# Performance work log

Hardware: AMD Instinct MI355X
Metric: run time of the kernel (lower is better)

Reference implementation:

```python
"""Two-layer hybrid bidirectional encoder trunk.

Even layers: parallel head groups of (A) FNet-style 2-D Fourier mixing and (B) a
Conformer convolution module, sharing one combined input projection and one
output projection. Odd layers: (C) LFM2-style short gated convolution.
Every layer: macaron half-step SwiGLU FFN -> token mixer -> cross-attention into
256 memory tokens -> macaron half-step SwiGLU FFN, each sub-layer wrapped in
sandwich RMSNorm (pre-norm and post-norm, post-norm output added to residual).

Inputs : x (BATCH, SEQ, D_MODEL), mem (BATCH, MEM_LEN, D_MODEL), stacked weights.
Output : (BATCH, SEQ, D_MODEL).
"""
import jax, jax.numpy as jnp
from jax import lax

D_MODEL = 1024
BATCH = 8
SEQ = 2048
DEPTH = 2

MEM_LEN = 256
XA_HEADS = 4
XA_HEAD_DIM = D_MODEL // XA_HEADS
D_FF = 2816
FOURIER_WIDTH = D_MODEL // 2
FOURIER_GROUPS = 4
FOURIER_GC = FOURIER_WIDTH // FOURIER_GROUPS
CONV_WIDTH = D_MODEL // 2
CONV_GROUPS = 4
CONV_GC = CONV_WIDTH // CONV_GROUPS
CONFORMER_K = 31
EVEN_IN = FOURIER_WIDTH + 2 * CONV_WIDTH
EVEN_MIX = FOURIER_WIDTH + CONV_WIDTH
SHORT_WIDTH = D_MODEL
SHORT_K = 3
N_EVEN = (DEPTH + 1) // 2
N_ODD = DEPTH // 2
N_NORMS = 8
EPS = 1e-6
HALF = 0.5


def rms_norm(x, g):
    xf = x.astype(jnp.float32)
    y = xf * lax.rsqrt(jnp.mean(xf * xf, axis=-1, keepdims=True) + EPS)
    return (y * g.astype(jnp.float32)).astype(x.dtype)


def swiglu(x, w_gate, w_up, w_down):
    return (jax.nn.silu(x @ w_gate) * (x @ w_up)) @ w_down


def depthwise_conv(u, w):
    k = w.shape[0]
    pad = (k - 1) // 2
    return lax.conv_general_dilated(
        u, w[:, None, :].astype(u.dtype), window_strides=(1,),
        padding=((pad, k - 1 - pad),),
        dimension_numbers=("NWC", "WIO", "NWC"),
        feature_group_count=u.shape[-1])


def fourier_mix(u, w):
    b, s, _ = u.shape
    ug = u.reshape(b, s, FOURIER_GROUPS, FOURIER_GC).astype(jnp.float32)
    f = jnp.fft.fft2(ug, axes=(1, 3), norm="ortho").real.astype(u.dtype)
    y = jnp.einsum("bsgc,gcd->bsgd", f, w)
    return y.reshape(b, s, FOURIER_WIDTH)


def group_layer_norm(u, g, beta):
    b, s, _ = u.shape
    uf = u.reshape(b, s, CONV_GROUPS, CONV_GC).astype(jnp.float32)
    mu = jnp.mean(uf, axis=-1, keepdims=True)
    var = jnp.mean(jnp.square(uf - mu), axis=-1, keepdims=True)
    y = ((uf - mu) * lax.rsqrt(var + EPS)).reshape(b, s, CONV_WIDTH)
    return (y * g.astype(jnp.float32) + beta.astype(jnp.float32)).astype(u.dtype)


def even_mixer(h, w_in, fourier_w, dw_w, dw_b, gn_g, gn_b, w_out):
    z = h @ w_in
    u_f = z[..., :FOURIER_WIDTH]
    u_val = z[..., FOURIER_WIDTH:FOURIER_WIDTH + CONV_WIDTH]
    u_gate = z[..., FOURIER_WIDTH + CONV_WIDTH:]
    y_a = fourier_mix(u_f, fourier_w)
    c = u_val * jax.nn.sigmoid(u_gate)
    c = depthwise_conv(c, dw_w) + dw_b
    y_b = jax.nn.silu(group_layer_norm(c, gn_g, gn_b))
    return jnp.concatenate([y_a, y_b], axis=-1) @ w_out


def odd_mixer(h, w_in, conv_w, w_out):
    z = h @ w_in
    b_gate, c_gate, v = jnp.split(z, 3, axis=-1)
    y = b_gate * depthwise_conv(c_gate * v, conv_w)
    return y @ w_out


def cross_attention(h, m, wq, wkv, wo):
    b, s, _ = h.shape
    q = (h @ wq).reshape(b, s, XA_HEADS, XA_HEAD_DIM)
    kv = m @ wkv
    k, v = jnp.split(kv, 2, axis=-1)
    k = k.reshape(b, MEM_LEN, XA_HEADS, XA_HEAD_DIM)
    v = v.reshape(b, MEM_LEN, XA_HEADS, XA_HEAD_DIM)
    scores = jnp.einsum("bshd,bmhd->bhsm", q.astype(jnp.float32),
                        k.astype(jnp.float32)) * (XA_HEAD_DIM ** -0.5)
    p = jax.nn.softmax(scores, axis=-1).astype(h.dtype)
    o = jnp.einsum("bhsm,bmhd->bshd", p, v).reshape(b, s, D_MODEL)
    return o @ wo


def setup_inputs(seed: int = 0) -> dict:
    key = jax.random.key(seed)
    ks = jax.random.split(key, 24)
    f32 = jnp.float32

    def nrm(k, shape, fan_in):
        return jax.random.normal(k, shape, f32) * (fan_in ** -0.5)

    def gain(k, shape):
        return 1.0 + 0.05 * jax.random.normal(k, shape, f32)

    def bias(k, shape):
        return 0.02 * jax.random.normal(k, shape, f32)

    return {
        "x": jax.random.normal(ks[0], (BATCH, SEQ, D_MODEL), f32),
        "mem": jax.random.normal(ks[1], (BATCH, MEM_LEN, D_MODEL), f32),
        "norm_g": gain(ks[2], (DEPTH, N_NORMS, D_MODEL)),
        "mem_norm_g": gain(ks[3], (DEPTH, D_MODEL)),
        "ffn_w_gate": nrm(ks[4], (DEPTH, 2, D_MODEL, D_FF), D_MODEL),
        "ffn_w_up": nrm(ks[5], (DEPTH, 2, D_MODEL, D_FF), D_MODEL),
        "ffn_w_down": nrm(ks[6], (DEPTH, 2, D_FF, D_MODEL), D_FF),
        "xa_wq": nrm(ks[7], (DEPTH, D_MODEL, D_MODEL), D_MODEL),
        "xa_wkv": nrm(ks[8], (DEPTH, D_MODEL, 2 * D_MODEL), D_MODEL),
        "xa_wo": nrm(ks[9], (DEPTH, D_MODEL, D_MODEL), D_MODEL),
        "ev_w_in": nrm(ks[10], (N_EVEN, D_MODEL, EVEN_IN), D_MODEL),
        "ev_fourier_w": nrm(ks[11], (N_EVEN, FOURIER_GROUPS, FOURIER_GC, FOURIER_GC), FOURIER_GC),
        "ev_dw_w": nrm(ks[12], (N_EVEN, CONFORMER_K, CONV_WIDTH), CONFORMER_K),
        "ev_dw_b": bias(ks[13], (N_EVEN, CONV_WIDTH)),
        "ev_gn_g": gain(ks[14], (N_EVEN, CONV_WIDTH)),
        "ev_gn_b": bias(ks[15], (N_EVEN, CONV_WIDTH)),
        "ev_w_out": nrm(ks[16], (N_EVEN, EVEN_MIX, D_MODEL), EVEN_MIX),
        "od_w_in": nrm(ks[17], (N_ODD, D_MODEL, 3 * SHORT_WIDTH), D_MODEL),
        "od_conv_w": nrm(ks[18], (N_ODD, SHORT_K, SHORT_WIDTH), SHORT_K),
        "od_w_out": nrm(ks[19], (N_ODD, SHORT_WIDTH, D_MODEL), SHORT_WIDTH),
    }


def reference(x, mem, norm_g, mem_norm_g, ffn_w_gate, ffn_w_up, ffn_w_down,
              xa_wq, xa_wkv, xa_wo, ev_w_in, ev_fourier_w, ev_dw_w, ev_dw_b,
              ev_gn_g, ev_gn_b, ev_w_out, od_w_in, od_conv_w, od_w_out):
    for l in range(DEPTH):
        g = norm_g[l]
        h = swiglu(rms_norm(x, g[0]), ffn_w_gate[l, 0], ffn_w_up[l, 0], ffn_w_down[l, 0])
        x = x + HALF * rms_norm(h, g[1])
        h = rms_norm(x, g[2])
        i = l // 2
        if l % 2 == 0:
            h = even_mixer(h, ev_w_in[i], ev_fourier_w[i], ev_dw_w[i], ev_dw_b[i],
                           ev_gn_g[i], ev_gn_b[i], ev_w_out[i])
        else:
            h = odd_mixer(h, od_w_in[i], od_conv_w[i], od_w_out[i])
        x = x + rms_norm(h, g[3])
        m = rms_norm(mem, mem_norm_g[l])
        h = cross_attention(rms_norm(x, g[4]), m, xa_wq[l], xa_wkv[l], xa_wo[l])
        x = x + rms_norm(h, g[5])
        h = swiglu(rms_norm(x, g[6]), ffn_w_gate[l, 1], ffn_w_up[l, 1], ffn_w_down[l, 1])
        x = x + HALF * rms_norm(h, g[7])
    return x
```

## Files before the change

kernel.hip:

```cpp
#include <hip/hip_runtime.h>
#include <hip/hip_cooperative_groups.h>
#include <cstdio>
#include <cstdint>
namespace cg = cooperative_groups;
namespace pg8 {
#define PG8_LAS __attribute__((address_space(3)))
typedef unsigned short bf16_t;
typedef short bf16x8 __attribute__((ext_vector_type(8)));
typedef float f32x4 __attribute__((ext_vector_type(4)));
typedef unsigned u32x4 __attribute__((ext_vector_type(4)));
constexpr int BM = 256, BK = 64, HALF = 128, HTB = HALF * BK * 2  , STAGE_BYTES = 8 * HTB, NXCD = 8, WGM = 8;

__host__ __device__ __forceinline__ int lds_byte(int r, int c) { const int st = (r >> 4) * 2 + (c >> 5), rr = r & 15, cc = c & 31, ob = rr * 64 + cc * 2; return st * 1024 + (ob ^ (((ob >> 9) & 1) << 5)); }
__host__ __device__ __forceinline__ void stage_rc(int b, int& R, int& C) { const int st = b / 1024, sb = b % 1024, swz = sb ^ (((sb >> 9) & 1) << 5); R = (st >> 1) * 16 + swz / 64; C = (st & 1) * 32 + (swz % 64) / 2; }
__host__ __device__ __forceinline__ int perm32(int rho) { const int n = rho >> 4, i = rho & 15; return 8 * (i >> 2) + 4 * n + (i & 3); }

struct Unit { int pm, pn; };
struct Gemm { const bf16_t* A; const bf16_t* Bt; int M, N, K, a_mod; };

struct StaticOrder {
    int nM, nN, nwg, G, c;
    __host__ __device__ void init(int M, int N, int G_, int c_) { nM = M / BM; nN = N / BM; nwg = nM * nN; G = G_; c = c_; }
    __host__ __device__ bool next(int i, Unit& u) const {
        const long L = (long)i * G + c; if (L >= nwg) return false;
        int wgid = (int)L; { const int q = nwg / NXCD, r = nwg % NXCD, xcd = wgid % NXCD, off = wgid / NXCD; wgid = (xcd < r ? xcd * (q + 1) : r * (q + 1) + (xcd - r) * q) + off; }
        const int nig = WGM * nN, gid = wgid / nig, fm = gid * WGM, gsz = (nM - fm) < WGM ? (nM - fm) : WGM;
        u.pm = fm + ((wgid % nig) % gsz); u.pn = (wgid % nig) / gsz; return true;
    }
    __device__ __forceinline__ void a_ready(const Unit&) const {}
    __device__ __forceinline__ void done(const Unit&) const {}
};

__device__ __forceinline__ unsigned cvt_pk_bf16(float lo, float hi) { unsigned r; asm volatile("v_cvt_pk_bf16_f32 %0, %1, %2" : "=v"(r) : "v"(lo), "v"(hi)); return r; }
typedef float f32x2 __attribute__((ext_vector_type(2)));
typedef float f32x2 __attribute__((ext_vector_type(2)));
constexpr float NORM_EPS = 1e-6f;
__device__ __forceinline__ float rstd_of(float ss) { return __builtin_amdgcn_rsqf(ss * (1.0f / 1024.0f) + NORM_EPS); }
__device__ __forceinline__ float fast_sigmoid(float v) { return __builtin_amdgcn_rcpf(1.0f + __expf(-v)); }
__device__ __forceinline__ const char* aptr(const Gemm& g, const Unit& u) { return (const char*)g.A + (size_t)(u.pm % g.a_mod) * ((size_t)BM * g.K * 2); }
__device__ __forceinline__ const char* bptr(const Gemm& g, const Unit& u) { return (const char*)g.Bt + (size_t)((u.pm / g.a_mod) * (g.N / BM) + u.pn) * ((size_t)BM * g.K * 2); }

struct EpiG {
    static constexpr bool PERM = true, AFTER_DRAIN = false;
    int mode, act; bf16_t* O; int ldc; const float* ss; float* ssout; int cdiv; long cbatch; int rdiv; long rsplit;
    __device__ __forceinline__ void operator()(const f32x4 (&acc)[2][2][4][2], const Unit& u, int wr, int wc, int fr, int fq) const {
        const int row0 = u.pm * BM + wr * 64 + fr;
        if (mode == 0 || mode == 2) {
            const int col0 = u.pn * BM + wc * 32 + 8 * fq;
#pragma unroll
            for (int ai = 0; ai < 2; ++ai)
#pragma unroll
                for (int m = 0; m < 4; ++m) {
                    const int row = row0 + ai * HALF + m * 16;
                    const float rs = ss ? rstd_of(ss[row]) : 1.0f;
                    float sq = 0.f;
                    bf16_t* rowp = O + (size_t)row * ldc + col0;
#pragma unroll
                    for (int bj = 0; bj < 2; ++bj) {
                        f32x4 v0 = acc[ai][bj][m][0] * rs, v1 = acc[ai][bj][m][1] * rs;
                        sq += (v0[0] * v0[0] + v0[1] * v0[1]) + (v0[2] * v0[2] + v0[3] * v0[3]) + (v1[0] * v1[0] + v1[1] * v1[1]) + (v1[2] * v1[2] + v1[3] * v1[3]);
                        u32x4 w; w.x = cvt_pk_bf16(v0[0], v0[1]); w.y = cvt_pk_bf16(v0[2], v0[3]); w.z = cvt_pk_bf16(v1[0], v1[1]); w.w = cvt_pk_bf16(v1[2], v1[3]);
                        *(u32x4*)(rowp + bj * HALF) = w;
                    }
                    if (mode == 2) { sq += __shfl_xor(sq, 16); sq += __shfl_xor(sq, 32); if (fq == 0) ssout[(size_t)row * 16 + u.pn * 4 + wc] = sq; }
                }
        } else if (mode == 1) {
            const int col0 = u.pn * HALF + wc * 32 + 8 * fq;
#pragma unroll
            for (int ai = 0; ai < 2; ++ai)
#pragma unroll
                for (int m = 0; m < 4; ++m) {
                    const int row = row0 + ai * HALF + m * 16;
                    const float rs = ss ? rstd_of(ss[row]) : 1.0f;
                    float o[8];
#pragma unroll
                    for (int n = 0; n < 2; ++n)
#pragma unroll
                        for (int j = 0; j < 4; ++j) {
                            const float a = acc[ai][0][m][n][j] * rs, b = acc[ai][1][m][n][j] * rs;
                            float r;
                            if (act == 0) r = a * fast_sigmoid(a) * b; else if (act == 1) r = a * fast_sigmoid(b); else r = a * b;
                            o[n * 4 + j] = r;
                        }
                    u32x4 w; w.x = cvt_pk_bf16(o[0], o[1]); w.y = cvt_pk_bf16(o[2], o[3]); w.z = cvt_pk_bf16(o[4], o[5]); w.w = cvt_pk_bf16(o[6], o[7]);
                    *(u32x4*)(O + (size_t)row * ldc + col0) = w;
                }
        } else {
            bf16_t* base = O + (size_t)(u.pn / cdiv) * cbatch + (size_t)(u.pn % cdiv) * BM + (size_t)(u.pm / rdiv) * rsplit + (size_t)(u.pm % rdiv) * BM * ldc;
            const int tok0 = u.pn * BM + wc * 32 + 8 * fq;
            f32x4 rsv[2][2];
#pragma unroll
            for (int bj = 0; bj < 2; ++bj)
#pragma unroll
                for (int n = 0; n < 2; ++n) { const f32x4 s4 = *(const f32x4*)(ss + tok0 + bj * HALF + 4 * n);
                    rsv[bj][n] = (f32x4){rstd_of(s4[0]), rstd_of(s4[1]), rstd_of(s4[2]), rstd_of(s4[3])}; }
#pragma unroll
            for (int ai = 0; ai < 2; ++ai)
#pragma unroll
                for (int m = 0; m < 4; ++m) {
                    const int rl = wr * 64 + fr + ai * HALF + m * 16;
                    bf16_t* rowp = base + (size_t)rl * ldc + wc * 32 + 8 * fq;
#pragma unroll
                    for (int bj = 0; bj < 2; ++bj) {
                        const f32x4 v0 = acc[ai][bj][m][0] * rsv[bj][0], v1 = acc[ai][bj][m][1] * rsv[bj][1];
                        u32x4 w; w.x = cvt_pk_bf16(v0[0], v0[1]); w.y = cvt_pk_bf16(v0[2], v0[3]); w.z = cvt_pk_bf16(v1[0], v1[1]); w.w = cvt_pk_bf16(v1[2], v1[3]);
                        *(u32x4*)(rowp + bj * HALF) = w;
                    }
                }
        }
    }
};
template <class Epi, class Sched, bool ALIGN_EPI = false, bool SP2 = false>
__device__ __forceinline__ void gemm_phase(PG8_LAS unsigned char* lds, const Gemm g, const Sched& S, const Epi& E) {
    int tid = threadIdx.x; asm volatile("" : "+v"(tid)); const int wid = __builtin_amdgcn_readfirstlane(tid >> 6), lane = tid & 63, wr = wid >> 2, wc = wid & 3, fr = lane & 15, fq = lane >> 4;
    const int K = g.K, nt = K / BK;
    unsigned voffA[2], voffB[2];
#pragma unroll
    for (int i = 0; i < 2; ++i) { int R, C; stage_rc(tid * 16 + i * 8192, R, C); const int Rb = Epi::PERM ? ((R & ~31) + perm32(R & 31)) : R;
        voffA[i] = (unsigned)(R * K + C) * 2u; voffB[i] = (unsigned)(Rb * K + C) * 2u; }
    const size_t kstep = (size_t)(BK * 2);
    const size_t hstep = (size_t)HALF * K * 2;
    const unsigned ldsw = (unsigned)wid * 1024u;
    const int aoff = lds_byte(wr * 64 + fr, fq * 8), boff = lds_byte(wc * 32 + fr, fq * 8);
#define PG8_SA(b, h) (((b) * 2 + (h)) * HTB)
#define PG8_SB(b, h) ((4 + (b) * 2 + (h)) * HTB)
#define PG8_STAGE(bufoff, gbase, voff) do { _Pragma("unroll") for (int _i = 0; _i < 2; ++_i) \
        __builtin_amdgcn_global_load_lds((const unsigned*)((const char*)(gbase) + (voff)[_i]), (PG8_LAS unsigned*)(lds + (bufoff) + ldsw + _i * 8192), 16, 0, 0); } while (0)
#define PG8_LDA(dst, b, h) do { _Pragma("unroll") for (int m = 0; m < 4; ++m) _Pragma("unroll") for (int k = 0; k < 2; ++k) dst[m][k] = *(const PG8_LAS bf16x8*)(lds + PG8_SA(b, h) + aoff + m * 2048 + k * 1024); } while (0)
#define PG8_LDB(dst, b, h) do { _Pragma("unroll") for (int n = 0; n < 2; ++n) _Pragma("unroll") for (int k = 0; k < 2; ++k) dst[n][k] = *(const PG8_LAS bf16x8*)(lds + PG8_SB(b, h) + boff + n * 2048 + k * 1024); } while (0)
#define PG8_MMA(ai, bj, At, Bt) do { __builtin_amdgcn_s_setprio(1); _Pragma("unroll") for (int m = 0; m < 4; ++m) _Pragma("unroll") for (int n = 0; n < 2; ++n) _Pragma("unroll") for (int k = 0; k < 2; ++k) \
        acc[ai][bj][m][n] = __builtin_amdgcn_mfma_f32_16x16x32_bf16(Bt[n][k], At[m][k], acc[ai][bj][m][n], 0, 0, 0); __builtin_amdgcn_s_setprio(0); } while (0)
#define PG8_WAIT_V(n) asm volatile("s_waitcnt vmcnt(" #n ")" ::: "memory")
#define PG8_WAIT_L(n) asm volatile("s_waitcnt lgkmcnt(" #n ")" ::: "memory")
#define PG8_BAR __builtin_amdgcn_s_barrier()
#define PG8_SCHED __builtin_amdgcn_sched_barrier(0)
    Unit cur, nxt; int ui = 0;
    if (!S.next(0, cur)) return;
    f32x4 acc[2][2][4][2];
#pragma unroll
    for (int a = 0; a < 2; ++a)
#pragma unroll
        for (int b = 0; b < 2; ++b)
#pragma unroll
            for (int m = 0; m < 4; ++m)
#pragma unroll
                for (int n = 0; n < 2; ++n) acc[a][b][m][n] = (f32x4){0.f, 0.f, 0.f, 0.f};
    bf16x8 At[4][2], B0[2][2], B1[2][2];
    const char* cA = aptr(g, cur); const char* cB = bptr(g, cur);
    S.a_ready(cur);
    if constexpr (SP2) {
        PG8_STAGE(PG8_SB(0, 0), cB, voffB); PG8_STAGE(PG8_SB(0, 1), cB + hstep, voffB); PG8_STAGE(PG8_SA(0, 0), cA, voffA); PG8_STAGE(PG8_SA(0, 1), cA + hstep, voffA);
        if (wr == 1) PG8_BAR;
        PG8_WAIT_V(2); PG8_BAR;
        PG8_STAGE(PG8_SB(1, 0), cB + kstep, voffB); PG8_STAGE(PG8_SA(1, 0), cA + kstep, voffA); PG8_STAGE(PG8_SB(1, 1), cB + hstep + kstep, voffB);
        PG8_WAIT_V(6); PG8_BAR;
    } else {
        PG8_STAGE(PG8_SB(0, 0), cB, voffB); PG8_STAGE(PG8_SA(0, 0), cA, voffA); PG8_STAGE(PG8_SB(0, 1), cB + hstep, voffB); PG8_STAGE(PG8_SA(0, 1), cA + hstep, voffA);
        if (wr == 1) PG8_BAR;
        PG8_WAIT_V(4); PG8_BAR;
        PG8_STAGE(PG8_SB(1, 0), cB + kstep, voffB); PG8_STAGE(PG8_SA(1, 0), cA + kstep, voffA); PG8_STAGE(PG8_SB(1, 1), cB + hstep + kstep, voffB);
        PG8_WAIT_V(6); PG8_BAR;
    }
    for (;;) {
        const bool has_next = S.next(ui + 1, nxt);
        const char* nA = has_next ? aptr(g, nxt) : cA; const char* nB = has_next ? bptr(g, nxt) : cB;
        for (int t = 0; t < nt; t += 2) {
            const bool last = (t == nt - 2);
            const char* a1 = cA + (size_t)(t + 1) * kstep;
            const char* a2 = last ? nA : cA + (size_t)(t + 2) * kstep; const char* b2 = last ? nB : cB + (size_t)(t + 2) * kstep;
            const char* a3 = a2 + kstep; const char* b3 = b2 + kstep;
            if (last && has_next) S.a_ready(nxt);
            if constexpr (SP2) {
            PG8_LDB(B0, 0, 0); PG8_LDB(B1, 0, 1); PG8_SCHED; PG8_LDA(At, 0, 0); PG8_STAGE(PG8_SA(1, 1), a1 + hstep, voffA);
            PG8_WAIT_V(8); PG8_WAIT_L(0); PG8_BAR; PG8_MMA(0, 0, At, B0); PG8_MMA(0, 1, At, B1); PG8_BAR; PG8_SCHED;
            PG8_LDA(At, 0, 1); PG8_STAGE(PG8_SB(0, 0), b2, voffB); PG8_STAGE(PG8_SB(0, 1), b2 + hstep, voffB); PG8_STAGE(PG8_SA(0, 0), a2, voffA);
            PG8_WAIT_V(8); PG8_WAIT_L(0); PG8_BAR; PG8_MMA(1, 0, At, B0); PG8_MMA(1, 1, At, B1); PG8_BAR; PG8_SCHED;
            PG8_LDB(B0, 1, 0); PG8_LDB(B1, 1, 1); PG8_SCHED; PG8_LDA(At, 1, 0); PG8_STAGE(PG8_SA(0, 1), a2 + hstep, voffA);
            PG8_WAIT_V(8); PG8_WAIT_L(0); PG8_BAR; PG8_MMA(0, 0, At, B0); PG8_MMA(0, 1, At, B1); PG8_BAR; PG8_SCHED;
            PG8_LDA(At, 1, 1); PG8_STAGE(PG8_SB(1, 0), b3, voffB); PG8_STAGE(PG8_SB(1, 1), b3 + hstep, voffB); PG8_STAGE(PG8_SA(1, 0), a3, voffA);
            PG8_WAIT_V(8); PG8_WAIT_L(0); PG8_BAR; PG8_MMA(1, 0, At, B0); PG8_MMA(1, 1, At, B1); PG8_BAR; PG8_SCHED;
            } else {
            PG8_LDB(B0, 0, 0); PG8_SCHED; PG8_LDA(At, 0, 0); PG8_STAGE(PG8_SA(1, 1), a1 + hstep, voffA);
            PG8_WAIT_L(8); PG8_BAR; PG8_WAIT_L(0); PG8_MMA(0, 0, At, B0); PG8_BAR; PG8_SCHED;
            PG8_LDB(B1, 0, 1); PG8_STAGE(PG8_SB(0, 0), b2, voffB);
            PG8_BAR; PG8_WAIT_L(0); PG8_MMA(0, 1, At, B1); PG8_BAR;
            PG8_LDA(At, 0, 1); PG8_STAGE(PG8_SA(0, 0), a2, voffA);
            PG8_BAR; PG8_WAIT_L(0); PG8_MMA(1, 0, At, B0); PG8_BAR; PG8_SCHED;
            PG8_STAGE(PG8_SB(0, 1), b2 + hstep, voffB);
            PG8_WAIT_V(6); PG8_BAR; PG8_MMA(1, 1, At, B1); PG8_BAR;
            PG8_LDB(B0, 1, 0); PG8_SCHED; PG8_LDA(At, 1, 0); PG8_STAGE(PG8_SA(0, 1), a2 + hstep, voffA);
            PG8_WAIT_L(8); PG8_BAR; PG8_WAIT_L(0); PG8_MMA(0, 0, At, B0); PG8_BAR; PG8_SCHED;
            PG8_LDB(B1, 1, 1); PG8_STAGE(PG8_SB(1, 0), b3, voffB);
            PG8_BAR; PG8_WAIT_L(0); PG8_MMA(0, 1, At, B1); PG8_BAR;
            PG8_LDA(At, 1, 1); PG8_STAGE(PG8_SA(1, 0), a3, voffA);
            PG8_BAR; PG8_WAIT_L(0); PG8_MMA(1, 0, At, B0); PG8_BAR; PG8_SCHED;
            PG8_STAGE(PG8_SB(1, 1), b3 + hstep, voffB);
            PG8_WAIT_V(6); PG8_BAR; PG8_MMA(1, 1, At, B1); PG8_BAR;
            }
        }
        if constexpr (ALIGN_EPI) { if (wr == 0) PG8_BAR; }
        if constexpr (!Epi::AFTER_DRAIN) { E(acc, cur, wr, wc, fr, fq); S.done(cur); }
        if (!has_next) break;
#pragma unroll
        for (int a = 0; a < 2; ++a)
#pragma unroll
            for (int b = 0; b < 2; ++b)
#pragma unroll
                for (int m = 0; m < 4; ++m)
#pragma unroll
                    for (int n = 0; n < 2; ++n) acc[a][b][m][n] = (f32x4){0.f, 0.f, 0.f, 0.f};
        cur = nxt; cA = nA; cB = nB; ++ui;
        if constexpr (ALIGN_EPI) { if (wr == 1) PG8_BAR; }
    }
    PG8_WAIT_V(0);
    if constexpr (!ALIGN_EPI) { if (wr == 0) PG8_BAR; }
    PG8_BAR;
    if constexpr (Epi::AFTER_DRAIN) { E.fused(acc, cur, wr, wc, fr, fq, lds, wid, lane); S.done(cur); }
#undef PG8_SA
#undef PG8_SB
#undef PG8_STAGE
#undef PG8_LDA
#undef PG8_LDB
#undef PG8_MMA
#undef PG8_WAIT_V
#undef PG8_WAIT_L
#undef PG8_BAR
#undef PG8_SCHED
}
}

#ifndef MK_PER_PHASE
#define MK_PER_PHASE 0
#endif
using pg8::bf16_t; using pg8::bf16x8; using pg8::f32x4; using pg8::u32x4;
typedef short s16x4 __attribute__((ext_vector_type(4)));
typedef unsigned u32x2 __attribute__((ext_vector_type(2)));
#define LAS __attribute__((address_space(3)))
constexpr int NWAVES = 8, NTHR = 512;
constexpr int T = 16384, D = 1024, FF = 2816, SEQ = 2048, NB = 8, MEMT = 2048;
constexpr size_t MiB = 1u << 20;
constexpr size_t WS_SSX = 0, WS_SSM = 131072, WS_G = 262144, WS_SSH = 1u << 20;
constexpr size_t WS_MEMB = 2 * MiB, WS_KV = 6 * MiB, WS_W = 22 * MiB;
constexpr size_t WS_WQ = 88 * MiB, WS_WINF = 104 * MiB, WS_WINVG = 106 * MiB, WS_WOUTEV = 108 * MiB, WS_WINCV = 110 * MiB, WS_WINB = 114 * MiB, WS_WOUTOD = 116 * MiB, WS_CMAT = 118 * MiB;
constexpr size_t WS_XB = 134 * MiB, WS_AR = 166 * MiB, WS_END = 254 * MiB;
constexpr int LDS_BYTES = 147456, TAB_OFF = 131072;
constexpr int NPHASE = 29;

struct Args { const float* in[20]; float* out; unsigned char* ws; int ph_lo, ph_hi; };

__device__ __forceinline__ float wave_sum(float v) {
#pragma unroll
    for (int o = 1; o < 64; o <<= 1) v += __shfl_xor(v, o);
    return v;
}
__device__ __forceinline__ unsigned pk2(float lo, float hi) { return pg8::cvt_pk_bf16(lo, hi); }
__device__ __forceinline__ float bf_lo(unsigned w) { return __uint_as_float(w << 16); }
__device__ __forceinline__ float bf_hi(unsigned w) { return __uint_as_float(w & 0xffff0000u); }

__device__ __forceinline__ void tr_item(const float* W, int ld, int K, int nsrc, bf16_t* WT, int drow, const float* gain, float scale, float* scr, int kb, int lane) {
    const int k0 = 64 * kb;
#pragma unroll 8
    for (int i = 0; i < 32; ++i) { const int kk = 2 * i + (lane >> 5); const float gsc = gain ? gain[k0 + kk] * scale : scale;
        scr[kk * 33 + (lane & 31)] = W[(size_t)(k0 + kk) * ld + nsrc + (lane & 31)] * gsc; }
    asm volatile("s_waitcnt lgkmcnt(0)" ::: "memory");
    const int c = lane & 7;
#pragma unroll
    for (int j = 0; j < 4; ++j) { const int n = (lane >> 3) + 8 * j; const float* s = scr + (8 * c) * 33 + n;
        u32x4 o; o.x = pk2(s[0 * 33], s[1 * 33]); o.y = pk2(s[2 * 33], s[3 * 33]); o.z = pk2(s[4 * 33], s[5 * 33]); o.w = pk2(s[6 * 33], s[7 * 33]);
        *(u32x4*)(WT + (size_t)(drow + n) * K + k0 + 8 * c) = o; }
    asm volatile("s_waitcnt lgkmcnt(0)" ::: "memory");
}

__device__ __forceinline__ void row_to_bf16_ss(const float* xrow, bf16_t* orow, float* ssp, int lane) {
    float s = 0.f;
#pragma unroll
    for (int j = 0; j < 4; ++j) { const f32x4 v = *(const f32x4*)(xrow + 256 * j + 4 * lane);
        s += (v[0] * v[0] + v[1] * v[1]) + (v[2] * v[2] + v[3] * v[3]);
        u32x2 o; o.x = pk2(v[0], v[1]); o.y = pk2(v[2], v[3]); *(u32x2*)(orow + 256 * j + 4 * lane) = o; }
    s = wave_sum(s);
    if (lane == 0) *ssp = s;
}

__device__ __forceinline__ void resid_phase(const float* xin, float* xout, bf16_t* hxb, float* SSH, float* SSX, const float* g, float alpha, int gw, int NGW, int lane) {
    for (int row = gw; row < T; row += NGW) {
        const float rs = pg8::rstd_of(wave_sum(lane < 16 ? SSH[(size_t)row * 16 + lane] : 0.f)) * alpha;
        float s = 0.f;
#pragma unroll
        for (int j = 0; j < 4; ++j) {
            const size_t off = (size_t)row * D + 256 * j + 4 * lane;
            const u32x2 hw = *(const u32x2*)(hxb + off);
            const f32x4 xv = *(const f32x4*)(xin + off);
            const f32x4 gv = *(const f32x4*)(g + 256 * j + 4 * lane);
            f32x4 o;
            o[0] = xv[0] + bf_lo(hw.x) * rs * gv[0]; o[1] = xv[1] + bf_hi(hw.x) * rs * gv[1];
            o[2] = xv[2] + bf_lo(hw.y) * rs * gv[2]; o[3] = xv[3] + bf_hi(hw.y) * rs * gv[3];
            s += (o[0] * o[0] + o[1] * o[1]) + (o[2] * o[2] + o[3] * o[3]);
            *(f32x4*)(xout + off) = o;
            u32x2 ob; ob.x = pk2(o[0], o[1]); ob.y = pk2(o[2], o[3]); *(u32x2*)(hxb + off) = ob;
        }
        s = wave_sum(s);
        if (lane == 0) SSX[row] = s;
    }
}

__device__ __forceinline__ void attn_phase(const bf16_t* Q, const bf16_t* Kb, const bf16_t* Vt, bf16_t* O, int G, int bid, int wave, int lane) {
    const int fr = lane & 15, fq = lane >> 4;
    for (int unit = bid; unit < 256; unit += G) {
        const int b = unit >> 5, h = (unit >> 3) & 3, qb = unit & 7;
        const int row0 = b * SEQ + qb * 256 + wave * 32;
        f32x4 S[2][16];
#pragma unroll
        for (int qt = 0; qt < 2; ++qt)
#pragma unroll
            for (int mt = 0; mt < 16; ++mt) S[qt][mt] = (f32x4){0.f, 0.f, 0.f, 0.f};
        const bf16_t* qp = Q + (size_t)(row0 + fr) * D + h * 256 + fq * 8;
        const bf16_t* kp = Kb + (size_t)(b * 256 + fr) * D + h * 256 + fq * 8;
#pragma unroll 1
        for (int ks = 0; ks < 8; ++ks) {
            const bf16x8 q0 = *(const bf16x8*)(qp + ks * 32), q1 = *(const bf16x8*)(qp + 16 * D + ks * 32);
#pragma unroll
            for (int mt = 0; mt < 16; ++mt) {
                const bf16x8 kf = *(const bf16x8*)(kp + (size_t)mt * 16 * D + ks * 32);
                S[0][mt] = __builtin_amdgcn_mfma_f32_16x16x32_bf16(kf, q0, S[0][mt], 0, 0, 0);
                S[1][mt] = __builtin_amdgcn_mfma_f32_16x16x32_bf16(kf, q1, S[1][mt], 0, 0, 0);
            }
        }
        float inv[2]; bf16x8 pf[2][8];
#pragma unroll
        for (int qt = 0; qt < 2; ++qt) {
            float mx = -3.0e38f;
#pragma unroll
            for (int mt = 0; mt < 16; ++mt)
#pragma unroll
                for (int r = 0; r < 4; ++r) mx = fmaxf(mx, S[qt][mt][r]);
            mx = fmaxf(mx, __shfl_xor(mx, 16)); mx = fmaxf(mx, __shfl_xor(mx, 32));
            float sum = 0.f;
#pragma unroll
            for (int mt = 0; mt < 16; ++mt)
#pragma unroll
                for (int r = 0; r < 4; ++r) { const float e = __expf(S[qt][mt][r] - mx); S[qt][mt][r] = e; sum += e; }
            sum += __shfl_xor(sum, 16); sum += __shfl_xor(sum, 32);
            inv[qt] = 1.0f / sum;
#pragma unroll
            for (int kc = 0; kc < 8; ++kc) {
                u32x4 w; w.x = pk2(S[qt][2 * kc][0], S[qt][2 * kc][1]); w.y = pk2(S[qt][2 * kc][2], S[qt][2 * kc][3]);
                w.z = pk2(S[qt][2 * kc + 1][0], S[qt][2 * kc + 1][1]); w.w = pk2(S[qt][2 * kc + 1][2], S[qt][2 * kc + 1][3]);
                pf[qt][kc] = __builtin_bit_cast(bf16x8, w);
            }
        }
        const bf16_t* vp = Vt + (size_t)(h * 256 + fr) * MEMT + b * 256 + 4 * fq;
        bf16_t* op = O + (size_t)(row0 + fr) * D + h * 256 + 4 * fq;
#pragma unroll 2
        for (int dt = 0; dt < 16; ++dt) {
            f32x4 o0 = (f32x4){0.f, 0.f, 0.f, 0.f}, o1 = (f32x4){0.f, 0.f, 0.f, 0.f};
#pragma unroll
            for (int kc = 0; kc < 8; ++kc) {
                const u32x2 lo = *(const u32x2*)(vp + (size_t)dt * 16 * MEMT + kc * 32), hi = *(const u32x2*)(vp + (size_t)dt * 16 * MEMT + kc * 32 + 16);
                u32x4 w; w.x = lo.x; w.y = lo.y; w.z = hi.x; w.w = hi.y;
                const bf16x8 vf = __builtin_bit_cast(bf16x8, w);
                o0 = __builtin_amdgcn_mfma_f32_16x16x32_bf16(vf, pf[0][kc], o0, 0, 0, 0);
                o1 = __builtin_amdgcn_mfma_f32_16x16x32_bf16(vf, pf[1][kc], o1, 0, 0, 0);
            }
            u32x2 w0, w1; w0.x = pk2(o0[0] * inv[0], o0[1] * inv[0]); w0.y = pk2(o0[2] * inv[0], o0[3] * inv[0]);
            w1.x = pk2(o1[0] * inv[1], o1[1] * inv[1]); w1.y = pk2(o1[2] * inv[1], o1[3] * inv[1]);
            *(u32x2*)(op + dt * 16) = w0; *(u32x2*)(op + 16 * D + dt * 16) = w1;
        }
    }
}

__device__ __forceinline__ void convln_phase(const bf16_t* C, bf16_t* Ycat, const float* dww, const float* dwb, const float* gng, const float* gnb, float* lds, int first, int nblk, int bid, int tid) {
    if (bid < first) return;
    const int wave = tid >> 6, lane = tid & 63;
    float* Cin = lds;
    float* Cout = lds + 94 * 128;
    for (int it = bid - first; it < 1024; it += nblk) {
        const int g = it & 3, sc = (it >> 2) & 31, b = it >> 7, s0 = sc * 64;
        for (int ch = tid; ch < 94 * 16; ch += NTHR) {
            const int r = ch >> 4, c8 = (ch & 15) * 8, s = s0 - 15 + r;
            f32x4 a = (f32x4){0.f, 0.f, 0.f, 0.f}, bb = a;
            if (s >= 0 && s < SEQ) { const u32x4 w = *(const u32x4*)(C + (size_t)(b * SEQ + s) * 512 + g * 128 + c8);
                a = (f32x4){bf_lo(w.x), bf_hi(w.x), bf_lo(w.y), bf_hi(w.y)}; bb = (f32x4){bf_lo(w.z), bf_hi(w.z), bf_lo(w.w), bf_hi(w.w)}; }
            *(f32x4*)(Cin + r * 128 + c8) = a; *(f32x4*)(Cin + r * 128 + c8 + 4) = bb;
        }
        __syncthreads();
        {
            const int ch = tid & 127, rg = tid >> 7;
            float w[31];
#pragma unroll
            for (int k = 0; k < 31; ++k) w[k] = dww[k * 512 + g * 128 + ch];
            const float bias = dwb[g * 128 + ch];
            float acc[16];
#pragma unroll
            for (int r = 0; r < 16; ++r) acc[r] = bias;
#pragma unroll
            for (int i = 0; i < 46; ++i) {
                const float v = Cin[(rg * 16 + i) * 128 + ch];
#pragma unroll
                for (int r = 0; r < 16; ++r) { if (i - r >= 0 && i - r < 31) acc[r] += v * w[i - r]; }
            }
#pragma unroll
            for (int r = 0; r < 16; ++r) Cout[(rg * 16 + r) * 128 + ch] = acc[r];
        }
        __syncthreads();
        {
            const float g0 = gng[g * 128 + 2 * lane], g1 = gng[g * 128 + 2 * lane + 1], b0 = gnb[g * 128 + 2 * lane], b1 = gnb[g * 128 + 2 * lane + 1];
#pragma unroll
            for (int rr = 0; rr < 8; ++rr) {
                const int r = wave * 8 + rr;
                const float v0 = Cout[r * 128 + 2 * lane], v1 = Cout[r * 128 + 2 * lane + 1];
                const float mu = wave_sum(v0 + v1) * (1.0f / 128.0f);
                const float d0 = v0 - mu, d1 = v1 - mu;
                const float var = wave_sum(d0 * d0 + d1 * d1) * (1.0f / 128.0f);
                const float rs = __builtin_amdgcn_rsqf(var + 1e-6f);
                float y0 = d0 * rs * g0 + b0, y1 = d1 * rs * g1 + b1;
                y0 = y0 * pg8::fast_sigmoid(y0); y1 = y1 * pg8::fast_sigmoid(y1);
                *(unsigned*)(Ycat + (size_t)(b * SEQ + s0 + r) * D + 512 + g * 128 + 2 * lane) = pk2(y0, y1);
            }
        }
        __syncthreads();
    }
}

__device__ __forceinline__ void conv3_phase(const bf16_t* CV, bf16_t* BG, const float* cw, int gw, int NGW, int lane) {
    for (int row = gw; row < T; row += NGW) {
        const int s = row & (SEQ - 1);
#pragma unroll
        for (int hlf = 0; hlf < 2; ++hlf) {
            const int c0 = hlf * 512 + 8 * lane;
            const size_t off = (size_t)row * D + c0;
            const u32x4 z = (u32x4){0u, 0u, 0u, 0u};
            const u32x4 cm = (s > 0) ? *(const u32x4*)(CV + off - D) : z;
            const u32x4 cc = *(const u32x4*)(CV + off);
            const u32x4 cp = (s < SEQ - 1) ? *(const u32x4*)(CV + off + D) : z;
            const u32x4 bg = *(const u32x4*)(BG + off);
            const f32x4 w0a = *(const f32x4*)(cw + c0), w0b = *(const f32x4*)(cw + c0 + 4);
            const f32x4 w1a = *(const f32x4*)(cw + D + c0), w1b = *(const f32x4*)(cw + D + c0 + 4);
            const f32x4 w2a = *(const f32x4*)(cw + 2 * D + c0), w2b = *(const f32x4*)(cw + 2 * D + c0 + 4);
            u32x4 ow;
#pragma unroll
            for (int j = 0; j < 4; ++j) {
                const float w00 = (j < 2) ? w0a[2 * j] : w0b[2 * j - 4], w01 = (j < 2) ? w0a[2 * j + 1] : w0b[2 * j - 3];
                const float w10 = (j < 2) ? w1a[2 * j] : w1b[2 * j - 4], w11 = (j < 2) ? w1a[2 * j + 1] : w1b[2 * j - 3];
                const float w20 = (j < 2) ? w2a[2 * j] : w2b[2 * j - 4], w21 = (j < 2) ? w2a[2 * j + 1] : w2b[2 * j - 3];
                const float y0 = bf_lo(bg[j]) * (w00 * bf_lo(cm[j]) + w10 * bf_lo(cc[j]) + w20 * bf_lo(cp[j]));
                const float y1 = bf_hi(bg[j]) * (w01 * bf_hi(cm[j]) + w11 * bf_hi(cc[j]) + w21 * bf_hi(cp[j]));
                ow[j] = pk2(y0, y1);
            }
            *(u32x4*)(BG + off) = ow;
        }
    }
}

__device__ __forceinline__ void fold_phase(const float* Win  , const float* Gm, const float* gain, bf16_t* WINF, float* lds, int G, int bid, int tid) {
    float* Gs = lds;
    float* Ws = lds + 16384;
    for (int it = bid; it < 128; it += G) {
        const int cs = it >> 6, g = (it >> 4) & 3, kb = it & 15, k0 = 64 * kb;
        const float* gsrc = Gm + (size_t)(g * 2 + cs) * 16384;
        for (int i = tid; i < 4096; i += NTHR) *(f32x4*)(Gs + 4 * i) = *(const f32x4*)(gsrc + 4 * i);
        for (int i = tid; i < 64 * 32; i += NTHR) { const int kk = i >> 5, c4 = (i & 31) * 4;
            f32x4 v = *(const f32x4*)(Win + (size_t)(k0 + kk) * 1536 + g * 128 + c4); v = v * gain[k0 + kk];
            *(f32x4*)(Ws + kk * 132 + c4) = v; }
        __syncthreads();
        const int d = tid & 127, kg = tid >> 7;
        float acc[16];
#pragma unroll
        for (int kk = 0; kk < 16; ++kk) acc[kk] = 0.f;
        for (int c = 0; c < 128; c += 4) {
            const float g0 = Gs[(c + 0) * 128 + d], g1 = Gs[(c + 1) * 128 + d], g2 = Gs[(c + 2) * 128 + d], g3 = Gs[(c + 3) * 128 + d];
#pragma unroll
            for (int kk = 0; kk < 16; ++kk) { const f32x4 w4 = *(const f32x4*)(Ws + (kg * 16 + kk) * 132 + c);
                acc[kk] += (w4[0] * g0 + w4[1] * g1) + (w4[2] * g2 + w4[3] * g3); }
        }
        bf16_t* dst = WINF + (size_t)(cs * 512 + g * 128 + d) * 1024 + k0 + kg * 16;
        u32x4 o0, o1;
        o0.x = pk2(acc[0], acc[1]); o0.y = pk2(acc[2], acc[3]); o0.z = pk2(acc[4], acc[5]); o0.w = pk2(acc[6], acc[7]);
        o1.x = pk2(acc[8], acc[9]); o1.y = pk2(acc[10], acc[11]); o1.z = pk2(acc[12], acc[13]); o1.w = pk2(acc[14], acc[15]);
        *(u32x4*)dst = o0; *(u32x4*)(dst + 8) = o1;
        __syncthreads();
    }
}

__global__ void __launch_bounds__(NTHR, 2) mk_fwd(Args a) {
    extern __shared__ __attribute__((aligned(16))) unsigned char lds[];
    cg::grid_group grid = cg::this_grid();
    const int G = gridDim.x, bid = blockIdx.x;
    const int NGW = G * NWAVES;
    const float* norm_g = a.in[2];

    for (int ph = a.ph_lo; ph < a.ph_hi; ++ph) {
    int tid = threadIdx.x; asm volatile("" : "+v"(tid));
    unsigned char* ws = a.ws; asm volatile("" : "+s"(ws));
    const int lane = tid & 63, wave = __builtin_amdgcn_readfirstlane(tid >> 6);
    const int gw = bid * NWAVES + wave;
    float* SSX = (float*)(ws + WS_SSX); float* SSH = (float*)(ws + WS_SSH); float* SSM = (float*)(ws + WS_SSM); float* GM = (float*)(ws + WS_G);
    bf16_t* MEMB = (bf16_t*)(ws + WS_MEMB);
    bf16_t* XB = (bf16_t*)(ws + WS_XB);
    bf16_t* AR = (bf16_t*)(ws + WS_AR);
    bf16_t* HB = AR;
    bf16_t* PT = AR; bf16_t* CGLU = AR + 16 * MiB; bf16_t* YCAT = AR + 24 * MiB;
    bf16_t* CV = AR; bf16_t* BG = AR + 16 * MiB;
    bf16_t* QB = AR; bf16_t* OB = AR + 16 * MiB;
    bf16_t* CMAT = (bf16_t*)(ws + WS_CMAT);
    bf16_t* WINF = (bf16_t*)(ws + WS_WINF);
        int nj = 0, l = 0, k = -1;
        if (ph == 0) {
            float* tab = (float*)(lds + TAB_OFF);
            for (int j = tid; j < 2048; j += NTHR) tab[j] = cospif((float)j * (1.0f / 1024.0f));
            __syncthreads();
            for (int it = bid; it < 64; it += G) {
                const int g = it >> 4, cs = (it >> 3) & 1, cb = it & 7, d = tid & 127, ci = tid >> 7;
                const float* Wf = a.in[11] + (size_t)g * 16384;
                float acc[4] = {0.f, 0.f, 0.f, 0.f};
                const int cbase = cb * 16 + ci * 4;
                for (int j = 0; j < 128; ++j) {
                    const float w = Wf[j * 128 + d];
#pragma unroll
                    for (int i = 0; i < 4; ++i) { const int idx = (j * (cbase + i)) & 127; acc[i] += tab[(16 * idx + (cs ? 1536 : 0)) & 2047] * w; }
                }
#pragma unroll
                for (int i = 0; i < 4; ++i) GM[(size_t)(g * 2 + cs) * 16384 + (cbase + i) * 128 + d] = acc[i] * (1.0f / 512.0f);
            }
            for (int kr = gw; kr < SEQ; kr += NGW) {
#pragma unroll
                for (int i = 0; i < 8; ++i) {
                    const int col = i * 512 + lane * 8, cs = col >> 11, s = col & 2047;
                    float v[8];
#pragma unroll
                    for (int e = 0; e < 8; ++e) v[e] = tab[(kr * (s + e) + (cs ? 512 : 0)) & 2047];
                    u32x4 o; o.x = pk2(v[0], v[1]); o.y = pk2(v[2], v[3]); o.z = pk2(v[4], v[5]); o.w = pk2(v[6], v[7]);
                    *(u32x4*)(CMAT + (size_t)kr * 4096 + col) = o;
                }
            }
            for (int row = gw; row < T; row += NGW) row_to_bf16_ss(a.in[0] + (size_t)row * D, XB + (size_t)row * D, SSX + row, lane);
            for (int row = gw; row < MEMT; row += NGW) row_to_bf16_ss(a.in[1] + (size_t)row * D, MEMB + (size_t)row * D, SSM + row, lane);
            float* scr = (float*)(lds + wave * 16384);
            int rotc = 0;
#define CONV_TASK(SRC, LD, KK, N0, NC, DST, INTER, BOFF, GAIN, SCALE) do { \
            const int nblk_ = (NC) / 32, nit_ = ((KK) / 64) * nblk_; \
            for (int it = (gw + NGW - (rotc % NGW)) % NGW; it < nit_; it += NGW) { const int kb_ = it / nblk_, n_ = 32 * (it % nblk_); \
                const int drow_ = (INTER) ? (256 * (n_ >> 7) + (n_ & 127) + (BOFF)) : (n_ + (BOFF)); \
                tr_item((SRC), (LD), (KK), (N0) + n_, (DST), drow_, (GAIN), (SCALE), scr, kb_, lane); } \
            rotc += nit_; } while (0)
            for (int ll = 0; ll < 2; ++ll) {
                for (int j = 0; j < 2; ++j) {
                    bf16_t* wgu = (bf16_t*)(ws + WS_W + (size_t)(ll * 2 + j) * (16 * MiB + MiB / 2));
                    bf16_t* wd = wgu + (size_t)5632 * 1024;
                    const float* gn = norm_g + (size_t)(ll * 8 + (j ? 6 : 0)) * D;
                    const size_t wo = (size_t)(ll * 2 + j) * D * FF;
                    CONV_TASK(a.in[4] + wo, FF, D, 0, FF, wgu, 1, 0, gn, 1.0f);
                    CONV_TASK(a.in[5] + wo, FF, D, 0, FF, wgu, 1, 128, gn, 1.0f);
                    CONV_TASK(a.in[6] + wo, D, FF, 0, D, wd, 0, 0, (const float*)nullptr, 1.0f);
                }
                bf16_t* wq = (bf16_t*)(ws + WS_WQ + (size_t)ll * 8 * MiB);
                CONV_TASK(a.in[7] + (size_t)ll * D * D, D, D, 0, D, wq, 0, 0, norm_g + (size_t)(ll * 8 + 4) * D, 0.0625f);
                CONV_TASK(a.in[8] + (size_t)ll * D * 2 * D, 2 * D, D, 0, 2 * D, wq + (size_t)D * D, 0, 0, a.in[3] + (size_t)ll * D, 1.0f);
                CONV_TASK(a.in[9] + (size_t)ll * D * D, D, D, 0, D, wq + (size_t)3 * D * D, 0, 0, (const float*)nullptr, 1.0f);
            }
            CONV_TASK(a.in[10], 1536, D, 512, 512, (bf16_t*)(ws + WS_WINVG), 1, 0, norm_g + 2 * D, 1.0f);
            CONV_TASK(a.in[10], 1536, D, 1024, 512, (bf16_t*)(ws + WS_WINVG), 1, 128, norm_g + 2 * D, 1.0f);
            CONV_TASK(a.in[16], D, D, 0, D, (bf16_t*)(ws + WS_WOUTEV), 0, 0, (const float*)nullptr, 1.0f);
            CONV_TASK(a.in[17], 3 * D, D, 0, D, (bf16_t*)(ws + WS_WINB), 0, 0, norm_g + (8 + 2) * D, 1.0f);
            CONV_TASK(a.in[17], 3 * D, D, D, D, (bf16_t*)(ws + WS_WINCV), 1, 0, norm_g + (8 + 2) * D, 1.0f);
            CONV_TASK(a.in[17], 3 * D, D, 2 * D, D, (bf16_t*)(ws + WS_WINCV), 1, 128, norm_g + (8 + 2) * D, 1.0f);
            CONV_TASK(a.in[19], D, D, 0, D, (bf16_t*)(ws + WS_WOUTOD), 0, 0, (const float*)nullptr, 1.0f);
#undef CONV_TASK
        } else {
            l = (ph - 1) / 14; k = (ph - 1) % 14;
            const float* gl = norm_g + (size_t)l * 8 * D;
            if (k == 2 || k == 6 || k == 10 || k == 13) {
                const float* xin = (l == 0 && k == 2) ? a.in[0] : a.out;
                const int gi = (k == 2) ? 1 : (k == 6) ? 3 : (k == 10) ? 5 : 7;
                resid_phase(xin, a.out, XB, SSH, SSX, gl + gi * D, (k == 2 || k == 13) ? 0.5f : 1.0f, gw, NGW, lane);
                if (k == 2 && l == 0) fold_phase(a.in[10], GM, norm_g + 2 * D, WINF, (float*)lds, G, bid, tid);
            } else if (k == 8) {
                attn_phase(QB, (const bf16_t*)(ws + WS_KV + (size_t)l * 8 * MiB), (const bf16_t*)(ws + WS_KV + (size_t)l * 8 * MiB + 4 * MiB), OB, G, bid, wave, lane);
            } else if (k == 4) {
                if (l == 0) { nj = 1; convln_phase(CGLU, YCAT, a.in[12], a.in[13], a.in[14], a.in[15], (float*)lds, G / 2, G - G / 2, bid, tid); }
                else conv3_phase(CV, BG, a.in[18], gw, NGW, lane);
            } else if (k == 0) nj = (l == 0) ? 5 : 1;
            else if (k == 3) nj = 2;
            else nj = 1;
        }
        for (int j = 0; j < nj; ++j) {
            pg8::Gemm g; pg8::EpiG E; int rot = 0;
            g.a_mod = 1 << 20; g.M = T; g.N = D; g.K = D; g.A = XB; g.Bt = XB;
            E.mode = 0; E.act = 0; E.O = XB; E.ldc = D; E.ss = nullptr; E.ssout = SSH; E.cdiv = 1 << 20; E.cbatch = 0; E.rdiv = 1 << 20; E.rsplit = 0;
            const int fj = (k >= 11) ? 1 : 0;
            bf16_t* wgu = (bf16_t*)(ws + WS_W + (size_t)(l * 2 + fj) * (16 * MiB + MiB / 2));
            bf16_t* wq = (bf16_t*)(ws + WS_WQ + (size_t)l * 8 * MiB);
            if (k == 0 || k == 11) {
                if (j == 0) { g.A = XB; g.Bt = wgu; g.N = 2 * FF; E.mode = 1; E.act = 0; E.O = HB; E.ldc = FF; E.ss = SSX; }
                else { const int jj = j - 1, ll = jj >> 1; bf16_t* wkv = (bf16_t*)(ws + WS_WQ + (size_t)ll * 8 * MiB) + (size_t)D * D;
                    bf16_t* kb = (bf16_t*)(ws + WS_KV + (size_t)ll * 8 * MiB);
                    rot = 128 + 32 * jj; E.ss = SSM;
                    if ((jj & 1) == 0) { g.A = MEMB; g.Bt = wkv; g.M = MEMT; g.N = D; E.mode = 0; E.O = kb; E.ldc = D; }
                    else { g.A = wkv + (size_t)D * D; g.Bt = MEMB; g.M = D; g.N = MEMT; E.mode = 3; E.O = kb + 2 * MiB; E.ldc = MEMT; } }
            } else if (k == 1 || k == 12) { g.A = HB; g.Bt = wgu + (size_t)5632 * 1024; g.K = FF; E.mode = 2; E.O = XB; }
            else if (k == 3) {
                if (l == 0) {
                    if (j == 0) { g.A = WINF; g.Bt = XB; g.M = D; g.N = T; E.mode = 3; E.O = PT; E.ldc = 4096; E.ss = SSX; E.cdiv = 8; E.cbatch = 512 * 4096; E.rdiv = 2; E.rsplit = 2048; }
                    else { g.Bt = (bf16_t*)(ws + WS_WINVG); E.mode = 1; E.act = 1; E.O = CGLU; E.ldc = 512; E.ss = SSX; }
                } else {
                    if (j == 0) { g.Bt = (bf16_t*)(ws + WS_WINCV); g.N = 2 * D; E.mode = 1; E.act = 2; E.O = CV; E.ldc = D; E.ss = SSX; }
                    else { g.Bt = (bf16_t*)(ws + WS_WINB); E.mode = 0; E.O = BG; E.ss = SSX; }
                }
            } else if (k == 4) { g.A = CMAT; g.Bt = PT; g.N = 512; g.K = 4096; g.a_mod = 8; E.mode = 0; E.O = YCAT; }
            else if (k == 5) { g.A = (l == 0) ? YCAT : BG; g.Bt = (bf16_t*)(ws + ((l == 0) ? WS_WOUTEV : WS_WOUTOD)); E.mode = 2; E.O = XB; }
            else if (k == 7) { g.Bt = wq; E.mode = 0; E.O = QB; E.ss = SSX; }
            else { g.A = OB; g.Bt = wq + (size_t)3 * D * D; E.mode = 2; E.O = XB; }
            pg8::StaticOrder S; S.init(g.M, g.N, G, (bid + G - rot) % G);
            pg8::gemm_phase<pg8::EpiG, pg8::StaticOrder, true, true>((PG8_LAS unsigned char*)lds, g, S, E);
        }
        if (ph + 1 < a.ph_hi) grid.sync();
    }
}

extern "C" void kernel_launch(void* const* d_in, const int* in_sizes, int n_in, void* d_out, int out_size, void* d_ws, size_t ws_size, hipStream_t stream) {
    static int grid = 0;
    if (grid == 0) {
        if (n_in != 20 || out_size != T * D || ws_size < WS_END) { fprintf(stderr, "kernel_launch: unexpected shapes n_in %d out %d ws %zu\n", n_in, out_size, ws_size); grid = -1; return; }
        int dev = 0, cus = 0, per_cu = 0;
        hipGetDevice(&dev);
        hipDeviceGetAttribute(&cus, hipDeviceAttributeMultiprocessorCount, dev);
        if (hipFuncSetAttribute((const void*)mk_fwd, hipFuncAttributeMaxDynamicSharedMemorySize, LDS_BYTES) != hipSuccess) { fprintf(stderr, "kernel_launch: hipFuncSetAttribute failed\n"); grid = -1; return; }
        if (hipOccupancyMaxActiveBlocksPerMultiprocessor(&per_cu, (const void*)mk_fwd, NTHR, LDS_BYTES) != hipSuccess || per_cu < 1) { fprintf(stderr, "kernel_launch: occupancy query gave %d\n", per_cu); per_cu = 1; }
        (void)hipGetLastError();
        grid = cus;
    }
    if (grid < 0) return;
    Args a{};
    for (int i = 0; i < 20; ++i) a.in[i] = (const float*)d_in[i];
    a.out = (float*)d_out; a.ws = (unsigned char*)d_ws;
#if MK_PER_PHASE
    for (int p = 0; p < NPHASE; ++p) { a.ph_lo = p; a.ph_hi = p + 1; hipLaunchKernelGGL(mk_fwd, dim3(grid), dim3(NTHR), LDS_BYTES, stream, a); }
#else
    a.ph_lo = 0; a.ph_hi = NPHASE;
    void* args[] = {&a};
    hipError_t e = hipLaunchCooperativeKernel((const void*)mk_fwd, dim3(grid), dim3(NTHR), args, LDS_BYTES, stream);
    if (e != hipSuccess) fprintf(stderr, "cooperative launch failed: %s (grid %d)\n", hipGetErrorString(e), grid);
#endif
}
```

Measured before the change: 2.956 ms.

## Replace cooperative grid.sync with hierarchical per-XCD atomic barrier

After phase 0, every grid-wide cooperative sync is replaced by a custom two-level barrier. Blocks first count arrivals per XCD, then one leader per XCD joins a top-level counter, and each XCD is released through a per-XCD generation word. The aim is to cut the cost of the global barrier that runs between each of the many phases of the persistent kernel. In exchange it adds hand-written atomics and fences and a spin timeout fallback, which bring memory-ordering and deadlock risks, plus a reliance on reading the XCC id from a hardware register.

```diff
diff --git a/kernel.hip b/kernel.hip
--- a/kernel.hip
+++ b/kernel.hip
@@ -243,7 +243,8 @@
 constexpr size_t WS_MEMB = 2 * MiB, WS_KV = 6 * MiB, WS_W = 22 * MiB;
 constexpr size_t WS_WQ = 88 * MiB, WS_WINF = 104 * MiB, WS_WINVG = 106 * MiB, WS_WOUTEV = 108 * MiB, WS_WINCV = 110 * MiB, WS_WINB = 114 * MiB, WS_WOUTOD = 116 * MiB, WS_CMAT = 118 * MiB;
 constexpr size_t WS_XB = 134 * MiB, WS_AR = 166 * MiB, WS_END = 254 * MiB;
-constexpr int LDS_BYTES = 147456, TAB_OFF = 131072;
+constexpr int LDS_BYTES = 147456, TAB_OFF = 131072, MISC_OFF = TAB_OFF + 8192;
+constexpr size_t WS_BAR = 768 * 1024;
 constexpr int NPHASE = 29;
 
 struct Args { const float* in[20]; float* out; unsigned char* ws; int ph_lo, ph_hi; };
@@ -450,6 +451,73 @@
         }
     }
 }
+#define XB_TMO      128
+#define XB_XCNT(j)  (256  + 64 * (j))
+#define XB_XSUB(j)  (1280 + 64 * (j))
+#define XB_XGEN(j)  (2304 + 64 * (j))
+#define XB_TOP      3328
+#define XB_TOPGEN   3392
+#define XCD_BAR_WORDS 3456
+#define XB_SPIN_CAP (1u << 18)
+
+__device__ __forceinline__ unsigned xb_ld(unsigned* p)              { return __hip_atomic_load(p, __ATOMIC_RELAXED, __HIP_MEMORY_SCOPE_AGENT); }
+__device__ __forceinline__ unsigned xb_add(unsigned* p, unsigned v) { return __hip_atomic_fetch_add(p, v, __ATOMIC_RELAXED, __HIP_MEMORY_SCOPE_AGENT); }
+__device__ __forceinline__ unsigned xb_xcc_id() { return (unsigned)__builtin_amdgcn_s_getreg((3 << 11) | 20) & 0xFu; }
+#define XB_SPIN(cond, bar) do { unsigned _sp = 0; while (cond) { __builtin_amdgcn_s_sleep(1); \
+    if ((++_sp & 255u) == 0u) { if (xb_ld(&(bar)[XB_TMO])) break; if (_sp > XB_SPIN_CAP) { atomicAdd(&(bar)[XB_TMO], 1u); break; } } } } while (0)
+
+struct XcdBarrier {
+    unsigned* bar; unsigned x;
+    volatile LAS unsigned* st;
+};
+
+__device__ __forceinline__ XcdBarrier xcd_barrier_post(unsigned* bar, volatile LAS unsigned* st) {
+    XcdBarrier b; b.bar = bar; b.x = xb_xcc_id(); b.st = st;
+    if (threadIdx.x == 0) (void)xb_add(&bar[XB_XCNT(b.x)], 1u);
+    return b;
+}
+__device__ __forceinline__ void xcd_barrier_complete(unsigned* bar, unsigned x, unsigned& nloc, unsigned& nx) {
+    const unsigned G = gridDim.x * gridDim.y * gridDim.z;
+    unsigned sum, cnt, mine, sp = 0u;
+    for (;;) {
+        sum = 0u; cnt = 0u; mine = 0u;
+#pragma unroll
+        for (unsigned j = 0; j < 16; ++j) { const unsigned c = xb_ld(&bar[XB_XCNT(j)]); sum += c; cnt += (c > 0u) ? 1u : 0u; mine = (j == x) ? c : mine; }
+        if (sum == G) break;
+        __builtin_amdgcn_s_sleep(1);
+        if ((++sp & 255u) == 0u) { if (xb_ld(&bar[XB_TMO])) break; if (sp > XB_SPIN_CAP) { atomicAdd(&bar[XB_TMO], 1u); break; } }
+    }
+    nloc = mine > 0u ? mine : 1u; nx = cnt > 0u ? cnt : 1u;
+}
+
+__device__ __forceinline__ void xcd_barrier(const XcdBarrier& b) {
+    asm volatile("s_waitcnt vmcnt(0)" ::: "memory");
+    __syncthreads();
+    if (threadIdx.x == 0) {
+        unsigned* bar = b.bar;
+        __builtin_amdgcn_s_waitcnt(0);
+        unsigned nloc = b.st[0], nx = b.st[1];
+        if (nloc == 0u) { xcd_barrier_complete(bar, b.x, nloc, nx); b.st[0] = nloc; b.st[1] = nx; }
+        const unsigned old = xb_add(&bar[XB_XSUB(b.x)], 1u);
+        const unsigned gen = old / nloc;
+        if (old + 1u == (gen + 1u) * nloc) {
+            __builtin_amdgcn_fence(__ATOMIC_RELEASE, "agent");
+            asm volatile("s_waitcnt vmcnt(0)" ::: "memory");
+            const unsigned og = xb_add(&bar[XB_TOP], 1u);
+            const unsigned tg = og / nx;
+            if (og + 1u == (tg + 1u) * nx) xb_add(&bar[XB_TOPGEN], 1u);
+            else XB_SPIN(xb_ld(&bar[XB_TOPGEN]) == tg, bar);
+            __builtin_amdgcn_fence(__ATOMIC_ACQUIRE, "agent");
+            xb_add(&bar[XB_XGEN(b.x)], 1u);
+            asm volatile("s_waitcnt vmcnt(0)" ::: "memory");
+        } else {
+            XB_SPIN(xb_ld(&bar[XB_XGEN(b.x)]) == gen, bar);
+            __builtin_amdgcn_fence(__ATOMIC_ACQUIRE, "agent");
+            asm volatile("s_waitcnt vmcnt(0)" ::: "memory");
+        }
+    }
+    __syncthreads();
+}
 
 __device__ __forceinline__ void fold_phase(const float* Win  , const float* Gm, const float* gain, bf16_t* WINF, float* lds, int G, int bid, int tid) {
     float* Gs = lds;
@@ -487,6 +555,10 @@
     const int G = gridDim.x, bid = blockIdx.x;
     const int NGW = G * NWAVES;
     const float* norm_g = a.in[2];
+    volatile LAS unsigned* MISC = (volatile LAS unsigned*)((LAS unsigned char*)lds + MISC_OFF);
+    if (threadIdx.x < 2) MISC[threadIdx.x] = 0u;
+    __syncthreads();
+    XcdBarrier bar; bar.bar = (unsigned*)(a.ws + WS_BAR); bar.x = 0; bar.st = MISC;
 
     for (int ph = a.ph_lo; ph < a.ph_hi; ++ph) {
     int tid = threadIdx.x; asm volatile("" : "+v"(tid));
@@ -505,6 +577,7 @@
     bf16_t* WINF = (bf16_t*)(ws + WS_WINF);
         int nj = 0, l = 0, k = -1;
         if (ph == 0) {
+            if (bid == 0) for (int i = tid; i < XCD_BAR_WORDS; i += NTHR) ((unsigned*)(ws + WS_BAR))[i] = 0u;
             float* tab = (float*)(lds + TAB_OFF);
             for (int j = tid; j < 2048; j += NTHR) tab[j] = cospif((float)j * (1.0f / 1024.0f));
             __syncthreads();
@@ -612,7 +685,10 @@
             pg8::StaticOrder S; S.init(g.M, g.N, G, (bid + G - rot) % G);
             pg8::gemm_phase<pg8::EpiG, pg8::StaticOrder, true, true>((PG8_LAS unsigned char*)lds, g, S, E);
         }
-        if (ph + 1 < a.ph_hi) grid.sync();
+        if (ph + 1 < a.ph_hi) {
+            if (ph == 0) { grid.sync(); bar = xcd_barrier_post((unsigned*)(a.ws + WS_BAR), MISC); }
+            else xcd_barrier(bar);
+        }
     }
 }
 
```

Measured after the change: 2.370 ms. 1.25x faster.
